# Kernel tuning notes

Hardware: AMD Instinct MI355X
Metric: run time of the kernel (lower is better)

## Reference

```python
import math
import jax, jax.numpy as jnp
from jax import lax

D_MODEL = 1024
BATCH = 4
SEQ = 8192
DEPTH = 2

GRID_W = 64
CTX_LEN = 256
Q_BLOCK = 128
ROPE_BASE = 10000.0
LN_EPS = 1e-6
RMS_EPS = 1e-6
DN_ALPHA = (2 * DEPTH) ** 0.25
DN_BETA = (8 * DEPTH) ** -0.25
FOURIER_GROUPS = 4
FOURIER_GROUP_DIM = D_MODEL // 8
FOURIER_WIDTH = FOURIER_GROUPS * FOURIER_GROUP_DIM
MLA_HEADS = 8
MLA_Q_LORA = D_MODEL // 4
MLA_KV_LORA = D_MODEL // 4
MLA_NOPE = 64
MLA_ROPE = 32
MLA_V = 64
MLA_SCALE = (MLA_NOPE + MLA_ROPE) ** -0.5
MLA_IN_WIDTH = FOURIER_WIDTH + MLA_Q_LORA + MLA_KV_LORA + MLA_ROPE
DIFF_HEADS = 8
DIFF_HEAD_DIM = 64
DIFF_QK_WIDTH = DIFF_HEADS * 2 * DIFF_HEAD_DIM
DIFF_V_WIDTH = DIFF_HEADS * 2 * DIFF_HEAD_DIM
DIFF_SCALE = DIFF_HEAD_DIM ** -0.5
FF_HIDDEN = int(math.ceil(8 * D_MODEL / 3 / 256)) * 256


def layer_norm(x, g=None, b=None):
    xf = x.astype(jnp.float32)
    mu = jnp.mean(xf, axis=-1, keepdims=True)
    var = jnp.mean(jnp.square(xf - mu), axis=-1, keepdims=True)
    y = (xf - mu) * lax.rsqrt(var + LN_EPS)
    if g is not None:
        y = y * g.astype(jnp.float32) + b.astype(jnp.float32)
    return y.astype(x.dtype)


def rms_norm(x, g):
    xf = x.astype(jnp.float32)
    y = xf * lax.rsqrt(jnp.mean(jnp.square(xf), axis=-1, keepdims=True) + RMS_EPS) * g.astype(jnp.float32)
    return y.astype(x.dtype)


def axial_rope(x, rows, cols):
    quarter = x.shape[-1] // 4
    inv = 1.0 / (ROPE_BASE ** (jnp.arange(quarter, dtype=jnp.float32) / quarter))
    bshape = (x.shape[1],) + (1,) * (x.ndim - 3) + (quarter,)
    xf = x.astype(jnp.float32)
    outs = []
    for pos, xh in ((rows, xf[..., :2 * quarter]), (cols, xf[..., 2 * quarter:])):
        ang = (pos.astype(jnp.float32)[:, None] * inv).reshape(bshape)
        cos, sin = jnp.cos(ang), jnp.sin(ang)
        x1, x2 = xh[..., :quarter], xh[..., quarter:]
        outs += [x1 * cos - x2 * sin, x1 * sin + x2 * cos]
    return jnp.concatenate(outs, axis=-1).astype(x.dtype)


def to_blocks(a):
    b, s = a.shape[0], a.shape[1]
    return jnp.moveaxis(a.reshape((b, s // Q_BLOCK, Q_BLOCK) + a.shape[2:]), 1, 0)


def from_blocks(o):
    nb, b, blk = o.shape[0], o.shape[1], o.shape[2]
    return jnp.moveaxis(o, 0, 1).reshape((b, nb * blk) + o.shape[3:])


def fourier_mix(u):
    b, n, _ = u.shape
    z = u.astype(jnp.float32).reshape(b, n, FOURIER_GROUPS, FOURIER_GROUP_DIM)
    z = jnp.fft.fft2(z, axes=(1, 3), norm='ortho').real
    return z.reshape(b, n, FOURIER_WIDTH).astype(u.dtype)


def mla_attend(qn, qr, kn, kr, v):
    s = jnp.einsum('bqhd,bkhd->bhqk', qn, kn) + jnp.einsum('bqhr,bkr->bhqk', qr, kr)
    p = jax.nn.softmax(s.astype(jnp.float32) * MLA_SCALE, axis=-1).astype(v.dtype)
    return jnp.einsum('bhqk,bkhd->bqhd', p, v)


def diff_attend(q, k, v, lam):
    s = jnp.einsum('bqhcd,bkhcd->bhcqk', q, k).astype(jnp.float32) * DIFF_SCALE
    p = jax.nn.softmax(s, axis=-1)
    a = (p[:, :, 0] - lam * p[:, :, 1]).astype(v.dtype)
    return jnp.einsum('bhqk,bkhe->bqhe', a, v)


def swiglu(h, w_gate, w_up, w_down):
    return (jax.nn.silu(h @ w_gate) * (h @ w_up)) @ w_down


def mixer_fourier_mla(h, hc, rows, cols, w_in, q_norm, w_uq, kv_norm, w_ukv, w_out, need_ctx):
    def project(z):
        b, n, _ = z.shape
        u = z @ w_in
        o1 = FOURIER_WIDTH
        o2 = o1 + MLA_Q_LORA
        o3 = o2 + MLA_KV_LORA
        f, cq, ckv, kr = u[..., :o1], u[..., o1:o2], u[..., o2:o3], u[..., o3:]
        q = (rms_norm(cq, q_norm) @ w_uq).reshape(b, n, MLA_HEADS, MLA_NOPE + MLA_ROPE)
        kv = (rms_norm(ckv, kv_norm) @ w_ukv).reshape(b, n, MLA_HEADS, MLA_NOPE + MLA_V)
        return f, q[..., :MLA_NOPE], q[..., MLA_NOPE:], kv[..., :MLA_NOPE], kv[..., MLA_NOPE:], kr

    b, s, _ = h.shape
    f, qn, qr, kn, v, kr = project(h)
    qr = axial_rope(qr, rows, cols)
    kr = axial_rope(kr, rows, cols)
    fc, qnc, qrc, knc, vc, krc = project(hc)
    kn_all = jnp.concatenate([knc, kn], axis=1)
    kr_all = jnp.concatenate([krc, kr], axis=1)
    v_all = jnp.concatenate([vc, v], axis=1)
    att = from_blocks(lax.map(lambda qb: mla_attend(qb[0], qb[1], kn_all, kr_all, v_all),
                              (to_blocks(qn), to_blocks(qr))))
    y = jnp.concatenate([fourier_mix(f), att.reshape(b, s, MLA_HEADS * MLA_V)], axis=-1) @ w_out
    yc = None
    if need_ctx:
        attc = mla_attend(qnc, qrc, knc, krc, vc)
        yc = jnp.concatenate([fourier_mix(fc), attc.reshape(b, hc.shape[1], MLA_HEADS * MLA_V)], axis=-1) @ w_out
    return y, yc


def mixer_diff(h, hc, rows, cols, w_in, lambda_q1, lambda_k1, lambda_q2, lambda_k2, subln, w_out,
               lambda_init, need_ctx):
    def project(z):
        b, n, _ = z.shape
        u = z @ w_in
        q = u[..., :DIFF_QK_WIDTH].reshape(b, n, DIFF_HEADS, 2, DIFF_HEAD_DIM)
        k = u[..., DIFF_QK_WIDTH:2 * DIFF_QK_WIDTH].reshape(b, n, DIFF_HEADS, 2, DIFF_HEAD_DIM)
        v = u[..., 2 * DIFF_QK_WIDTH:].reshape(b, n, DIFF_HEADS, 2 * DIFF_HEAD_DIM)
        return q, k, v

    def finish(o):
        b, n = o.shape[0], o.shape[1]
        o = rms_norm(o, subln) * (1.0 - lambda_init)
        return o.reshape(b, n, DIFF_V_WIDTH) @ w_out

    f32 = jnp.float32
    lam = (jnp.exp(jnp.sum(lambda_q1.astype(f32) * lambda_k1.astype(f32)))
           - jnp.exp(jnp.sum(lambda_q2.astype(f32) * lambda_k2.astype(f32))) + lambda_init)
    q, k, v = project(h)
    q = axial_rope(q, rows, cols)
    k = axial_rope(k, rows, cols)
    qc, kc, vc = project(hc)
    k_all = jnp.concatenate([kc, k], axis=1)
    v_all = jnp.concatenate([vc, v], axis=1)
    att = from_blocks(lax.map(lambda qb: diff_attend(qb, k_all, v_all, lam), to_blocks(q)))
    y = finish(att)
    yc = finish(diff_attend(qc, kc, vc, lam)) if need_ctx else None
    return y, yc


def setup_inputs(seed: int = 0) -> dict:
    key = jax.random.key(seed)
    ks = iter(jax.random.split(key, 48))

    def nrm(shape, scale):
        return jax.random.normal(next(ks), shape, jnp.float32) * scale

    def gain(n):
        return 1.0 + nrm((n,), 0.02)

    d = D_MODEL
    inp = {}
    inp['x'] = nrm((BATCH, SEQ, d), 1.0)
    inp['c'] = nrm((BATCH, d), 1.0)
    inp['ctx'] = nrm((BATCH, CTX_LEN, d), 1.0)
    inp['c_ctx'] = nrm((d,), 1.0)
    inp['l0_w_mod'] = nrm((d, 6 * d), 0.5 * d ** -0.5)
    inp['l0_b_mod'] = nrm((6 * d,), 0.02)
    inp['l0_w_in'] = nrm((d, MLA_IN_WIDTH), d ** -0.5)
    inp['l0_q_norm'] = gain(MLA_Q_LORA)
    inp['l0_w_uq'] = nrm((MLA_Q_LORA, MLA_HEADS * (MLA_NOPE + MLA_ROPE)), MLA_Q_LORA ** -0.5)
    inp['l0_kv_norm'] = gain(MLA_KV_LORA)
    inp['l0_w_ukv'] = nrm((MLA_KV_LORA, MLA_HEADS * (MLA_NOPE + MLA_V)), MLA_KV_LORA ** -0.5)
    inp['l0_w_out'] = nrm((FOURIER_WIDTH + MLA_HEADS * MLA_V, d), DN_BETA * (FOURIER_WIDTH + MLA_HEADS * MLA_V) ** -0.5)
    inp['l0_ln1_g'] = gain(d)
    inp['l0_ln1_b'] = nrm((d,), 0.02)
    inp['l0_w_gate'] = nrm((d, FF_HIDDEN), d ** -0.5)
    inp['l0_w_up'] = nrm((d, FF_HIDDEN), d ** -0.5)
    inp['l0_w_down'] = nrm((FF_HIDDEN, d), DN_BETA * FF_HIDDEN ** -0.5)
    inp['l0_ln2_g'] = gain(d)
    inp['l0_ln2_b'] = nrm((d,), 0.02)
    inp['l1_w_mod'] = nrm((d, 6 * d), 0.5 * d ** -0.5)
    inp['l1_b_mod'] = nrm((6 * d,), 0.02)
    inp['l1_w_in'] = nrm((d, 2 * DIFF_QK_WIDTH + DIFF_V_WIDTH), d ** -0.5)
    inp['l1_lambda_q1'] = nrm((DIFF_HEAD_DIM,), 0.1)
    inp['l1_lambda_k1'] = nrm((DIFF_HEAD_DIM,), 0.1)
    inp['l1_lambda_q2'] = nrm((DIFF_HEAD_DIM,), 0.1)
    inp['l1_lambda_k2'] = nrm((DIFF_HEAD_DIM,), 0.1)
    inp['l1_subln'] = gain(2 * DIFF_HEAD_DIM)
    inp['l1_w_out'] = nrm((DIFF_V_WIDTH, d), DN_BETA * DIFF_V_WIDTH ** -0.5)
    inp['l1_ln1_g'] = gain(d)
    inp['l1_ln1_b'] = nrm((d,), 0.02)
    inp['l1_w_gate'] = nrm((d, FF_HIDDEN), d ** -0.5)
    inp['l1_w_up'] = nrm((d, FF_HIDDEN), d ** -0.5)
    inp['l1_w_down'] = nrm((FF_HIDDEN, d), DN_BETA * FF_HIDDEN ** -0.5)
    inp['l1_ln2_g'] = gain(d)
    inp['l1_ln2_b'] = nrm((d,), 0.02)
    return inp


def reference(x, c, ctx, c_ctx,
              l0_w_mod, l0_b_mod, l0_w_in, l0_q_norm, l0_w_uq, l0_kv_norm, l0_w_ukv, l0_w_out,
              l0_ln1_g, l0_ln1_b, l0_w_gate, l0_w_up, l0_w_down, l0_ln2_g, l0_ln2_b,
              l1_w_mod, l1_b_mod, l1_w_in, l1_lambda_q1, l1_lambda_k1, l1_lambda_q2, l1_lambda_k2,
              l1_subln, l1_w_out, l1_ln1_g, l1_ln1_b, l1_w_gate, l1_w_up, l1_w_down, l1_ln2_g, l1_ln2_b):
    s = x.shape[1]
    ROWS = s // GRID_W
    rows = jnp.repeat(jnp.arange(ROWS, dtype=jnp.int32), GRID_W)
    cols = jnp.tile(jnp.arange(GRID_W, dtype=jnp.int32), ROWS)

    layers = [
        dict(w_mod=l0_w_mod, b_mod=l0_b_mod, ln1_g=l0_ln1_g, ln1_b=l0_ln1_b, w_gate=l0_w_gate,
             w_up=l0_w_up, w_down=l0_w_down, ln2_g=l0_ln2_g, ln2_b=l0_ln2_b,
             mix=(l0_w_in, l0_q_norm, l0_w_uq, l0_kv_norm, l0_w_ukv, l0_w_out)),
        dict(w_mod=l1_w_mod, b_mod=l1_b_mod, ln1_g=l1_ln1_g, ln1_b=l1_ln1_b, w_gate=l1_w_gate,
             w_up=l1_w_up, w_down=l1_w_down, ln2_g=l1_ln2_g, ln2_b=l1_ln2_b,
             mix=(l1_w_in, l1_lambda_q1, l1_lambda_k1, l1_lambda_q2, l1_lambda_k2, l1_subln, l1_w_out)),
    ]

    xc = ctx
    for i in range(DEPTH):
        p = layers[i]
        need_ctx = i < DEPTH - 1
        sh1, sc1, g1, sh2, sc2, g2 = jnp.split(jax.nn.silu(c)[:, None, :] @ p['w_mod'] + p['b_mod'], 6, axis=-1)
        csh1, csc1, cg1, csh2, csc2, cg2 = jnp.split(jax.nn.silu(c_ctx) @ p['w_mod'] + p['b_mod'], 6, axis=-1)
        h = layer_norm(x) * (1.0 + sc1) + sh1
        hc = layer_norm(xc) * (1.0 + csc1) + csh1
        if i % 2 == 0:
            y, yc = mixer_fourier_mla(h, hc, rows, cols, *p['mix'], need_ctx)
        else:
            lambda_init = 0.8 - 0.6 * math.exp(-0.3 * i)
            y, yc = mixer_diff(h, hc, rows, cols, *p['mix'], lambda_init, need_ctx)
        x = layer_norm(DN_ALPHA * x + g1 * y, p['ln1_g'], p['ln1_b'])
        h = layer_norm(x) * (1.0 + sc2) + sh2
        x = layer_norm(DN_ALPHA * x + g2 * swiglu(h, p['w_gate'], p['w_up'], p['w_down']), p['ln2_g'], p['ln2_b'])
        if need_ctx:
            xc = layer_norm(DN_ALPHA * xc + cg1 * yc, p['ln1_g'], p['ln1_b'])
# ... rest of the reference not shown
```

## Files before the change

kernel.hip:

```cpp
#include <hip/hip_runtime.h>
#include <hip/hip_cooperative_groups.h>
#include <cstdio>
#include <cstdint>
namespace cg = cooperative_groups;

#ifndef MK_MULTI
#define MK_MULTI 0
#endif

#define DI __device__ __forceinline__
#define LAS __attribute__((address_space(3)))
typedef unsigned short bf16_t;
typedef short bf16x8 __attribute__((ext_vector_type(8)));
typedef float f32x4 __attribute__((ext_vector_type(4)));
typedef float f32x2 __attribute__((ext_vector_type(2)));
typedef float f32x16 __attribute__((ext_vector_type(16)));
typedef unsigned u32x4 __attribute__((ext_vector_type(4)));
typedef unsigned u32x2 __attribute__((ext_vector_type(2)));
typedef __bf16 bf16x2_t __attribute__((ext_vector_type(2)));

constexpr int DM = 1024, NB = 4, SEQ = 8192, CTX = 256, TPB = SEQ + CTX  , ROWS = NB * TPB  , FF = 2816;
constexpr int NRT = ROWS / 256;
constexpr float LN_EPS = 1e-6f, RMS_EPS = 1e-6f;
constexpr float DN_ALPHA = 1.41421356237f;
constexpr float LOG2E = 1.4426950408889634f;
constexpr float MLA_QSCALE = 0.10206207261596577f * LOG2E;
constexpr float DIFF_QSCALE = 0.125f * LOG2E;
constexpr float LAMBDA_INIT = 0.35550906f;

constexpr size_t MiB = 1u << 20;
constexpr size_t WS_MOD = 0;
constexpr size_t WS_TAB16 = 256 * 1024;
constexpr size_t WS_TAB8 = WS_TAB16 + 16384;
constexpr size_t WS_BAR = 512 * 1024;
constexpr size_t WS_XC = 1 * MiB;
constexpr size_t WS_W = 5 * MiB;
constexpr size_t W_IN0 = WS_W;
constexpr size_t W_UQ = W_IN0 + 1280 * 1024 * 2;
constexpr size_t W_KN = W_UQ + 768 * 256 * 2;
constexpr size_t W_V0 = W_KN + 512 * 256 * 2;
constexpr size_t W_OUT0 = W_V0 + 512 * 256 * 2;
constexpr size_t W_GU0 = W_OUT0 + 1024 * 1024 * 2;
constexpr size_t W_D0 = W_GU0 + 5632 * 1024 * 2;
constexpr size_t W_QK1 = W_D0 + 1024 * 2816 * 2;
constexpr size_t W_V1 = W_QK1 + 2048 * 1024 * 2;
constexpr size_t W_OUT1 = W_V1 + 1024 * 1024 * 2;
constexpr size_t W_GU1 = W_OUT1 + 1024 * 1024 * 2;
constexpr size_t W_D1 = W_GU1 + 5632 * 1024 * 2;
constexpr size_t W_DC = W_D1 + 1024 * 2816 * 2;
constexpr size_t W_D256 = W_DC + 256 * 128 * 2;
constexpr size_t W_END = W_D256 + 256 * 512 * 2;
static_assert(W_END <= 56 * MiB, "weights region");
constexpr size_t WS_DN = 56 * MiB;
constexpr size_t WS_R2 = 184 * MiB;
constexpr size_t WS_R3 = 250 * MiB;
constexpr size_t WS_R4 = WS_R3 + (size_t)ROWS * 1280 * 2;
constexpr size_t WS_CQN = WS_R4, WS_CKVN = WS_R4 + (size_t)ROWS * 256 * 2;
constexpr size_t WS_R5 = WS_R4 + (size_t)ROWS * 512 * 2;
constexpr size_t WS_Q = WS_R5;
constexpr size_t WS_KN = WS_Q + (size_t)ROWS * 768 * 2;
constexpr size_t WS_KR = WS_KN + (size_t)ROWS * 512 * 2;
constexpr size_t WS_VT0 = WS_KR + (size_t)ROWS * 32 * 2;
constexpr size_t WS_END = WS_VT0 + (size_t)512 * ROWS * 2;
constexpr size_t WS_Y0 = WS_R5;
constexpr size_t WS_VT1 = WS_R3 + (size_t)ROWS * 2048 * 2;
static_assert(WS_END <= 512 * MiB, "workspace");
static_assert(WS_VT1 + (size_t)1024 * ROWS * 2 <= WS_END, "vt1");
static_assert(WS_R3 + (size_t)ROWS * FF * 2 <= WS_END, "hid");

DI int otid() { int t = threadIdx.x; asm volatile("" : "+v"(t)); return t; }
DI float wave_sum(float v) {
#pragma unroll
    for (int o = 1; o < 64; o <<= 1) v += __shfl_xor(v, o);
    return v;
}
DI unsigned cvtpk(float lo, float hi) { f32x2 v = {lo, hi}; bf16x2_t b = __builtin_convertvector(v, bf16x2_t); return __builtin_bit_cast(unsigned, b); }
DI float bf2f(unsigned short b) { return __uint_as_float(((unsigned)b) << 16); }
DI float bflo(unsigned w) { return __uint_as_float(w << 16); }
DI float bfhi(unsigned w) { return __uint_as_float(w & 0xffff0000u); }

namespace pg8 {
constexpr int BM = 256, BK = 64, HALF = 128, HTB = HALF * BK * 2, STAGE_BYTES = 8 * HTB, NXCD = 8, WGM = 8;
__host__ __device__ __forceinline__ int lds_byte(int r, int c) { const int st = (r >> 4) * 2 + (c >> 5), rr = r & 15, cc = c & 31, ob = rr * 64 + cc * 2; return st * 1024 + (ob ^ (((ob >> 9) & 1) << 5)); }
__host__ __device__ __forceinline__ void stage_rc(int b, int& R, int& C) { const int st = b / 1024, sb = b % 1024, swz = sb ^ (((sb >> 9) & 1) << 5); R = (st >> 1) * 16 + swz / 64; C = (st & 1) * 32 + (swz % 64) / 2; }
__host__ __device__ __forceinline__ int perm32(int rho) { const int n = rho >> 4, i = rho & 15; return 8 * (i >> 2) + 4 * n + (i & 3); }

struct Unit { int pm, pn, pb; };
struct Gemm {
    const bf16_t* A; const bf16_t* Bt; int nM, nN, nB, K, kseg;
    int a_rs, b_rs, a_seg, b_seg, a_bs, b_bs;
    int rot;
};
struct StaticOrder {
    int nM, nN, nwg, tot, G, c;
    DI void init(int nM_, int nN_, int nB_, int G_, int c_, int rot) { nM = nM_; nN = nN_; nwg = nM * nN; tot = nwg * nB_; G = G_; c = (c_ + G_ - (rot % G_)) % G_; }
    DI bool next(int i, Unit& u) const {
        const long L = (long)i * G + c; if (L >= tot) return false;
        u.pb = (int)(L / nwg); int wgid = (int)(L % nwg);
        { const int q = nwg / NXCD, r = nwg % NXCD, xcd = wgid % NXCD, off = wgid / NXCD; wgid = (xcd < r ? xcd * (q + 1) : r * (q + 1) + (xcd - r) * q) + off; }
        const int nig = WGM * nN, gid = wgid / nig, fm = gid * WGM, gsz = (nM - fm) < WGM ? (nM - fm) : WGM;
        u.pm = fm + ((wgid % nig) % gsz); u.pn = (wgid % nig) / gsz; return true;
    }
};

struct EpiStore {
    static constexpr bool PERM = true;
    bf16_t* O; int ldc, o_bs, ai_extra; float scale;
    DI void operator()(const f32x4 (&acc)[2][2][4][2], const Unit& u, int wr, int wc, int fr, int fq) const {
        const int row0 = u.pm * BM + wr * 64 + fr, col0 = u.pn * BM + wc * 32 + 8 * fq;
        bf16_t* base = O + (size_t)u.pb * o_bs;
#pragma unroll
        for (int ai = 0; ai < 2; ++ai)
#pragma unroll
            for (int m = 0; m < 4; ++m) { bf16_t* rowp = base + (size_t)(row0 + ai * HALF + m * 16) * ldc + (size_t)ai * ai_extra + col0;
#pragma unroll
                for (int bj = 0; bj < 2; ++bj) { const f32x4 v0 = acc[ai][bj][m][0] * scale, v1 = acc[ai][bj][m][1] * scale;
                    u32x4 w; w.x = cvtpk(v0[0], v0[1]); w.y = cvtpk(v0[2], v0[3]); w.z = cvtpk(v1[0], v1[1]); w.w = cvtpk(v1[2], v1[3]);
                    *(u32x4*)(rowp + bj * HALF) = w; } }
    }
};
struct EpiSwiglu {
    static constexpr bool PERM = true;
    bf16_t* O; int ldc;
    DI void operator()(const f32x4 (&acc)[2][2][4][2], const Unit& u, int wr, int wc, int fr, int fq) const {
        const int row0 = u.pm * BM + wr * 64 + fr, col0 = u.pn * HALF + wc * 32 + 8 * fq;
#pragma unroll
        for (int ai = 0; ai < 2; ++ai)
#pragma unroll
            for (int m = 0; m < 4; ++m) { bf16_t* rowp = O + (size_t)(row0 + ai * HALF + m * 16) * ldc + col0; float h[8];
#pragma unroll
                for (int n = 0; n < 2; ++n)
#pragma unroll
                    for (int i = 0; i < 4; ++i) { const float g = acc[ai][0][m][n][i], up = acc[ai][1][m][n][i];
                        h[n * 4 + i] = g * __builtin_amdgcn_rcpf(1.0f + __builtin_amdgcn_exp2f(-g * LOG2E)) * up; }
                u32x4 w; w.x = cvtpk(h[0], h[1]); w.y = cvtpk(h[2], h[3]); w.z = cvtpk(h[4], h[5]); w.w = cvtpk(h[6], h[7]);
                *(u32x4*)rowp = w; }
    }
};
template <int MODE> struct EpiRope {
    static constexpr bool PERM = false;
    bf16_t* O; int ldc; float qscale; int q_tiles, rope_from; const f32x2* tab;
    DI void operator()(const f32x4 (&acc)[2][2][4][2], const Unit& u, int wr, int wc, int fr, int fq) const {
        const float sc = u.pn < q_tiles ? qscale : 1.0f; const bool rope_tile = u.pn >= rope_from;
        const int col0 = u.pn * BM + wc * 32 + 4 * fq;
#pragma unroll
        for (int ai = 0; ai < 2; ++ai)
#pragma unroll
            for (int m = 0; m < 4; ++m) {
                const int row = u.pm * BM + ai * HALF + wr * 64 + m * 16 + fr; const int j = row % TPB; const int t = j - CTX;
                f32x4 cs0 = {1.f, 0.f, 1.f, 0.f}, cs1 = {1.f, 0.f, 1.f, 0.f};
                if (rope_tile && t >= 0) {
                    int pos, f0;
                    if (MODE == 16) { pos = (wc & 1) ? (t & 63) : (t >> 6); f0 = 4 * fq; } else { pos = (fq >> 1) ? (t & 63) : (t >> 6); f0 = 4 * (fq & 1); }
                    const f32x4* tp = (const f32x4*)(tab + pos * MODE + f0); cs0 = tp[0]; cs1 = tp[1];
// ... 300 lines not shown
        int base = 0;
#pragma unroll
        for (int j = 0; j < 12; ++j) { const int items = (jK[j] / 64) * (jN[j] / 32);
            for (int it = gw; it < items; it += NGW) transpose_item(a.in[jin[j]], jK[j], jN[j], j, ws, scr, it, lane);
            base += items; }
        u32x4 z = {0u, 0u, 0u, 0u};
        for (long i = gt; i < (1280 - 1056) * 1024 / 8; i += NGT) ((u32x4*)((bf16_t*)(ws + W_IN0) + (size_t)1056 * 1024))[i] = z;
    }
    {
        const float sc = 0.011048543456039806f;
        for (long i = gt; i < (long)4096 * 2048; i += NGT) { const int k = (int)(i >> 11), c8 = (int)(i & 2047) * 8; const int part = c8 >> 13, n0 = c8 & 8191; float v[8];
#pragma unroll
            for (int e = 0; e < 8; ++e) { const float ph = (float)((k * (n0 + e)) & 8191) * (1.0f / 8192.0f); v[e] = (part ? __builtin_amdgcn_sinf(ph) : __builtin_amdgcn_cosf(ph)) * sc; }
            u32x4 o; o.x = cvtpk(v[0], v[1]); o.y = cvtpk(v[2], v[3]); o.z = cvtpk(v[4], v[5]); o.w = cvtpk(v[6], v[7]);
            *(u32x4*)((bf16_t*)(ws + WS_DN) + (size_t)k * 16384 + c8) = o; }
        for (long i = gt; i < 256 * 512; i += NGT) { const int k = (int)(i >> 9), c = (int)(i & 511), part = c >> 8, n = c & 255; const float ph = (float)((k * n) & 255) * (1.0f / 256.0f);
            const float v = (part ? __builtin_amdgcn_sinf(ph) : __builtin_amdgcn_cosf(ph)) * 0.0625f; ((bf16_t*)(ws + W_D256))[i] = (bf16_t)(cvtpk(v, 0.f) & 0xffffu); }
        for (long i = gt; i < 256 * 128; i += NGT) { const int rr = (int)(i >> 7), c = (int)(i & 127), part = rr >> 7, l = rr & 127; const float ph = (float)((l * c) & 127) * (1.0f / 128.0f);
            const float v = (part ? -__builtin_amdgcn_sinf(ph) : __builtin_amdgcn_cosf(ph)) * 0.08838834764831845f; ((bf16_t*)(ws + W_DC))[i] = (bf16_t)(cvtpk(v, 0.f) & 0xffffu); }
        for (long i = gt; i < 128 * 16; i += NGT) { const int pos = (int)(i >> 4), f = (int)(i & 15); const float inv = 1.0f / powf(10000.0f, (float)f / 16.0f); const float ang = (float)pos * inv;
            ((f32x2*)(ws + WS_TAB16))[i] = (f32x2){cosf(ang), sinf(ang)}; }
        for (long i = gt; i < 128 * 8; i += NGT) { const int pos = (int)(i >> 3), f = (int)(i & 7); const float inv = 1.0f / powf(10000.0f, (float)f / 8.0f); const float ang = (float)pos * inv;
            ((f32x2*)(ws + WS_TAB8))[i] = (f32x2){cosf(ang), sinf(ang)}; }
    }
    {
        LAS float* red = (LAS float*)lds;
        for (int it = blockIdx.x; it < 2 * 96; it += G) {
            __syncthreads();
            const int layer = it / 96, n = (it % 96) * 64 + lane; const float* w = a.in[layer ? I1_WMOD : I0_WMOD]; const float* bm = a.in[layer ? I1_BMOD : I0_BMOD];
            float acc[5] = {0.f, 0.f, 0.f, 0.f, 0.f};
            for (int kk = 0; kk < 128; ++kk) { const int k = wave * 128 + kk; const float wv = w[(size_t)k * 6144 + n];
#pragma unroll
                for (int cls = 0; cls < 5; ++cls) { const float cv = cls < 4 ? a.in[I_C][cls * 1024 + k] : a.in[I_CCTX][k]; const float sl = cv / (1.0f + __expf(-cv)); acc[cls] += sl * wv; } }
#pragma unroll
            for (int cls = 0; cls < 5; ++cls) red[(wave * 5 + cls) * 64 + lane] = acc[cls];
            __syncthreads();
            if (tid < 320) { const int cls = tid >> 6, l = tid & 63; float s = 0.f;
#pragma unroll
                for (int w8 = 0; w8 < 8; ++w8) s += red[(w8 * 5 + cls) * 64 + l];
                const int nn = (it % 96) * 64 + l; ((float*)(ws + WS_MOD))[(size_t)(layer * 5 + cls) * 6144 + nn] = s + bm[nn]; }
        }
        __syncthreads();
    }
}

struct RowPass {
    const float* xl; const float* xc;
    float* ol; float* oc;
    const bf16_t* Y;
    const float* mod;
    int gate_off; const float* lng; const float* lnb;
    const float* mod2; int sc_off, sh_off;
    bf16_t* H;
};
DI void ln_stats(const f32x4 (&v)[4], float& mean, float& rstd) {
    float s = 0.f;
#pragma unroll
    for (int j = 0; j < 4; ++j) s += (v[j][0] + v[j][1]) + (v[j][2] + v[j][3]);
    mean = wave_sum(s) * (1.0f / DM); float q = 0.f;
#pragma unroll
    for (int j = 0; j < 4; ++j) { const f32x4 d = v[j] - mean; q += (d[0] * d[0] + d[1] * d[1]) + (d[2] * d[2] + d[3] * d[3]); }
    rstd = 1.0f / sqrtf(wave_sum(q) * (1.0f / DM) + LN_EPS);
}
DI void row_pass(const RowPass& P, int m, int lane) {
    const int b = m / TPB, j = m % TPB; const bool isctx = j < CTX; const int cls = isctx ? 4 : b;
    const size_t xoff = isctx ? (size_t)(b * CTX + j) * DM : (size_t)(b * SEQ + j - CTX) * DM;
    const float* xs = (isctx ? P.xc : P.xl) + xoff; float* xd = isctx ? P.oc : P.ol;
    f32x4 v[4];
#pragma unroll
    for (int jj = 0; jj < 4; ++jj) v[jj] = *(const f32x4*)(xs + 4 * lane + 256 * jj);
    if (P.Y) {
        const float* gate = P.mod + (size_t)cls * 6144 + P.gate_off;
#pragma unroll
        for (int jj = 0; jj < 4; ++jj) { const int c0 = 4 * lane + 256 * jj; const u32x2 yw = *(const u32x2*)(P.Y + (size_t)m * DM + c0); const f32x4 g = *(const f32x4*)(gate + c0);
            v[jj][0] = DN_ALPHA * v[jj][0] + g[0] * bflo(yw.x); v[jj][1] = DN_ALPHA * v[jj][1] + g[1] * bfhi(yw.x);
            v[jj][2] = DN_ALPHA * v[jj][2] + g[2] * bflo(yw.y); v[jj][3] = DN_ALPHA * v[jj][3] + g[3] * bfhi(yw.y); }
        float mean, rstd; ln_stats(v, mean, rstd);
#pragma unroll
        for (int jj = 0; jj < 4; ++jj) { const int c0 = 4 * lane + 256 * jj; const f32x4 g = *(const f32x4*)(P.lng + c0), bb = *(const f32x4*)(P.lnb + c0); v[jj] = (v[jj] - mean) * rstd * g + bb; }
        if (xd) {
#pragma unroll
            for (int jj = 0; jj < 4; ++jj) *(f32x4*)(xd + xoff + 4 * lane + 256 * jj) = v[jj];
        }
    }
    if (P.H) {
        float mean, rstd; ln_stats(v, mean, rstd);
        const float* sc = P.mod2 + (size_t)cls * 6144 + P.sc_off; const float* sh = P.mod2 + (size_t)cls * 6144 + P.sh_off;
#pragma unroll
        for (int jj = 0; jj < 4; ++jj) { const int c0 = 4 * lane + 256 * jj; const f32x4 s1 = *(const f32x4*)(sc + c0), s0 = *(const f32x4*)(sh + c0);
            const f32x4 hh = (v[jj] - mean) * rstd * (s1 + 1.0f) + s0; u32x2 w; w.x = cvtpk(hh[0], hh[1]); w.y = cvtpk(hh[2], hh[3]);
            *(u32x2*)(P.H + (size_t)m * DM + c0) = w; }
    }
}
DI void p3_row(const Args& a, int m, int lane) {
    unsigned char* ws = a.ws; const bf16_t* U = (const bf16_t*)(ws + WS_R3) + (size_t)m * 1280;
    const u32x2 qw = *(const u32x2*)(U + 512 + 4 * lane), kw = *(const u32x2*)(U + 768 + 4 * lane);
    float q[4] = {bflo(qw.x), bfhi(qw.x), bflo(qw.y), bfhi(qw.y)}, k[4] = {bflo(kw.x), bfhi(kw.x), bflo(kw.y), bfhi(kw.y)};
    const float qs = wave_sum(q[0] * q[0] + q[1] * q[1] + q[2] * q[2] + q[3] * q[3]), ks = wave_sum(k[0] * k[0] + k[1] * k[1] + k[2] * k[2] + k[3] * k[3]);
    const float qr = 1.0f / sqrtf(qs * (1.0f / 256.0f) + RMS_EPS), kr_ = 1.0f / sqrtf(ks * (1.0f / 256.0f) + RMS_EPS);
    const f32x4 qg = *(const f32x4*)(a.in[I0_QN] + 4 * lane), kg = *(const f32x4*)(a.in[I0_KVN] + 4 * lane);
    u32x2 w; w.x = cvtpk(q[0] * qr * qg[0], q[1] * qr * qg[1]); w.y = cvtpk(q[2] * qr * qg[2], q[3] * qr * qg[3]);
    *(u32x2*)((bf16_t*)(ws + WS_CQN) + (size_t)m * 256 + 4 * lane) = w;
    w.x = cvtpk(k[0] * kr_ * kg[0], k[1] * kr_ * kg[1]); w.y = cvtpk(k[2] * kr_ * kg[2], k[3] * kr_ * kg[3]);
    *(u32x2*)((bf16_t*)(ws + WS_CKVN) + (size_t)m * 256 + 4 * lane) = w;
    const int d = lane & 31, t = d >> 3, f = d & 7; const float val = bf2f(U[1024 + d]); const float par = __shfl_xor(val, 8);
    const int j = m % TPB, tt = j - CTX; float outv = val;
    if (tt >= 0) { const int pos = (t < 2) ? (tt >> 6) : (tt & 63); const f32x2 cs = ((const f32x2*)(ws + WS_TAB8))[pos * 8 + f];
        outv = (t & 1) ? (par * cs[1] + val * cs[0]) : (val * cs[0] - par * cs[1]); }
    if (lane < 32) ((bf16_t*)(ws + WS_KR))[(size_t)m * 32 + 16 * (t & 1) + 8 * (t >> 1) + f] = (bf16_t)(cvtpk(outv, 0.f) & 0xffffu);
}
DI void mirror_items(const Args& a, int gw, int NGW, int lane) {
    unsigned char* ws = a.ws; bf16_t* MIX = (bf16_t*)(ws + WS_R3); const bf16_t* At = (const bf16_t*)(ws + WS_R2);
    for (int it = gw; it < NB * 512; it += NGW) { const int b = it >> 9, ch = it & 511; const bf16_t* src = At + (size_t)ch * ROWS + b * TPB + CTX; float s = 0.f;
        for (int i = 0; i < 16; ++i) { const u32x4 w = *(const u32x4*)(src + (i * 64 + lane) * 8);
            s += (bflo(w.x) - bfhi(w.x)) + (bflo(w.y) - bfhi(w.y)) + (bflo(w.z) - bfhi(w.z)) + (bflo(w.w) - bfhi(w.w)); }
        s = wave_sum(s) * 0.011048543456039806f;
        if (lane == 0) MIX[(size_t)(b * TPB + CTX + 4096) * DM + ch] = (bf16_t)(cvtpk(s, 0.f) & 0xffffu); }
    for (int it = gw; it < NB * 4095; it += NGW) { const int b = it / 4095, k = 1 + it % 4095;
        const bf16_t* src = MIX + (size_t)(b * TPB + CTX + k) * DM; bf16_t* dst = MIX + (size_t)(b * TPB + CTX + 8192 - k) * DM;
        const int g = lane >> 4, l0 = 8 * (lane & 15); unsigned short e[8];
#pragma unroll
        for (int i = 0; i < 8; ++i) e[i] = src[g * 128 + ((128 - (l0 + i)) & 127)];
        u32x4 w; w.x = e[0] | ((unsigned)e[1] << 16); w.y = e[2] | ((unsigned)e[3] << 16); w.z = e[4] | ((unsigned)e[5] << 16); w.w = e[6] | ((unsigned)e[7] << 16);
        *(u32x4*)(dst + g * 128 + l0) = w; }
}

DI bool attn_unit_map(int L, int nunits_big, int& bh, int& qb) {
    if (L < nunits_big) { const int i = L >> 8, c = L & 255; bh = 4 * (c & 7) + i; qb = 1 + (c >> 3); return true; }
    bh = L - nunits_big; qb = 0; return bh < 32;
}
DI void attn_mla_unit(const Args& a, LAS unsigned char* lds, int bh, int qb) {
    unsigned char* ws = a.ws; const int tid = otid(), lane = tid & 63, wave = tid >> 6, r = lane & 31, h = lane >> 5;
    const int b = bh >> 3, hd = bh & 7; const int m = b * TPB + qb * 256 + wave * 32 + r;
    const bf16_t* Q = (const bf16_t*)(ws + WS_Q) + (size_t)m * 768;
    const bf16_t* KN = (const bf16_t*)(ws + WS_KN) + (size_t)(b * TPB) * 512 + hd * 64;
    const bf16_t* KR = (const bf16_t*)(ws + WS_KR) + (size_t)(b * TPB) * 32;
    const bf16_t* VT = (const bf16_t*)(ws + WS_VT0) + (size_t)(hd * 64) * ROWS + b * TPB;
    f32x16 o[2]; float l;
    attn_core<64, 32, 64>(o, l, lds, Q + hd * 64, Q + 512 + hd * 32, KN, 512, KR, 32, VT, ROWS, qb == 0 ? CTX / 64 : TPB / 64);
    const float il = 1.0f / l; bf16_t* dst = (bf16_t*)(ws + WS_R3) + (size_t)m * DM + 512 + hd * 64;
#pragma unroll
    for (int blk = 0; blk < 2; ++blk)
#pragma unroll
        for (int g = 0; g < 4; ++g) { u32x2 w; w.x = cvtpk(o[blk][4 * g] * il, o[blk][4 * g + 1] * il); w.y = cvtpk(o[blk][4 * g + 2] * il, o[blk][4 * g + 3] * il);
            *(u32x2*)(dst + 32 * blk + 8 * g + 4 * h) = w; }
}
DI void attn_diff_unit(const Args& a, LAS unsigned char* lds, int bh, int qb, float lam) {
    unsigned char* ws = a.ws; const int tid = otid(), lane = tid & 63, wave = tid >> 6, r = lane & 31, h = lane >> 5;
    const int b = bh >> 3, hd = bh & 7; const int m = b * TPB + qb * 256 + wave * 32 + r;
    const bf16_t* QK = (const bf16_t*)(ws + WS_R3);
    const bf16_t* VT = (const bf16_t*)(ws + WS_VT1) + (size_t)(hd * 128) * ROWS + b * TPB;
    LAS unsigned* stash = (LAS unsigned*)(lds + 55296) + wave * 2048 + lane;
    f32x16 o[4]; float l;
    {
        const bf16_t* q = QK + (size_t)m * 2048 + (hd * 2) * 64; const bf16_t* k = QK + (size_t)(b * TPB) * 2048 + 1024 + (hd * 2) * 64;
        attn_core<64, 0, 128>(o, l, lds, q, q, k, 2048, k, 2048, VT, ROWS, TPB / 64);
        const float il = 1.0f / l;
#pragma unroll
        for (int blk = 0; blk < 4; ++blk)
#pragma unroll
            for (int i = 0; i < 8; ++i) stash[(blk * 8 + i) * 64] = cvtpk(o[blk][2 * i] * il, o[blk][2 * i + 1] * il);
    }
    {
        const bf16_t* q = QK + (size_t)m * 2048 + (hd * 2 + 1) * 64; const bf16_t* k = QK + (size_t)(b * TPB) * 2048 + 1024 + (hd * 2 + 1) * 64;
        attn_core<64, 0, 128>(o, l, lds, q, q, k, 2048, k, 2048, VT, ROWS, TPB / 64);
    }
    const float il = lam / l; float ss = 0.f;
#pragma unroll
    for (int blk = 0; blk < 4; ++blk)
#pragma unroll
        for (int i = 0; i < 8; ++i) { const unsigned aw = stash[(blk * 8 + i) * 64]; const float x0 = bflo(aw) - o[blk][2 * i] * il, x1 = bfhi(aw) - o[blk][2 * i + 1] * il; o[blk][2 * i] = x0; o[blk][2 * i + 1] = x1; ss += x0 * x0 + x1 * x1; }
    ss += __shfl_xor(ss, 32);
    const float rn = (1.0f - LAMBDA_INIT) / sqrtf(ss * (1.0f / 128.0f) + RMS_EPS);
    const float* sub = a.in[I1_SUBLN]; bf16_t* dst = (bf16_t*)(ws + WS_R2) + (size_t)m * DM + hd * 128;
#pragma unroll
    for (int blk = 0; blk < 4; ++blk)
#pragma unroll
        for (int g = 0; g < 4; ++g) { const int d0 = 32 * blk + 8 * g + 4 * h; const f32x4 sg = *(const f32x4*)(sub + d0);
            u32x2 w; w.x = cvtpk(o[blk][4 * g] * rn * sg[0], o[blk][4 * g + 1] * rn * sg[1]); w.y = cvtpk(o[blk][4 * g + 2] * rn * sg[2], o[blk][4 * g + 3] * rn * sg[3]);
            *(u32x2*)(dst + d0) = w; }
}

constexpr int NPHASES = 18;
constexpr int LDS_BYTES = 147456;
struct GOp { int kind; pg8::Gemm g; bf16_t* O; int ldc, o_bs, ai_extra; float scale; int q_tiles, rope_from; };

DI bool get_gemm(int ph, int sub, const Args& a, GOp& op) {
    unsigned char* ws = a.ws;
    bf16_t* R2 = (bf16_t*)(ws + WS_R2); bf16_t* R3 = (bf16_t*)(ws + WS_R3);
    op.kind = 0; op.o_bs = 0; op.ai_extra = 0; op.scale = 1.0f; op.q_tiles = 0; op.rope_from = 0;
    pg8::Gemm& g = op.g; g.nB = 1; g.a_bs = 0; g.b_bs = 0; g.rot = 0; g.a_seg = 0; g.b_seg = 0;
#define SETK(k_) do { g.K = (k_); g.kseg = (k_) / 64; g.a_seg = (k_); g.b_seg = (k_); } while (0)
    switch (ph * 8 + sub) {
    case 2 * 8 + 0:
        g.A = R2; g.a_rs = 1024; g.nM = NRT; g.Bt = (const bf16_t*)(ws + W_IN0); g.b_rs = 1024; g.nN = 5; SETK(1024); op.O = R3; op.ldc = 1280; return true;
    case 3 * 8 + 0:
        g.A = (const bf16_t*)(ws + W_DC); g.a_rs = 128; g.nM = 1; g.Bt = R3; g.b_rs = 1280; g.nN = NRT; g.nB = 4; g.b_bs = 128; SETK(128);
        op.O = R2; op.ldc = ROWS; op.o_bs = 128 * ROWS; op.ai_extra = 384 * ROWS; return true;
    case 4 * 8 + 0:
        op.kind = 1; g.A = (const bf16_t*)(ws + WS_CQN); g.a_rs = 256; g.nM = NRT; g.Bt = (const bf16_t*)(ws + W_UQ); g.b_rs = 256; g.nN = 3; SETK(256);
        op.O = (bf16_t*)(ws + WS_Q); op.ldc = 768; op.scale = MLA_QSCALE; op.q_tiles = 3; op.rope_from = 2; return true;
    case 4 * 8 + 1:
        g.A = (const bf16_t*)(ws + WS_CKVN); g.a_rs = 256; g.nM = NRT; g.Bt = (const bf16_t*)(ws + W_KN); g.b_rs = 256; g.nN = 2; SETK(256); g.rot = 140;
        op.O = (bf16_t*)(ws + WS_KN); op.ldc = 512; return true;
    case 4 * 8 + 2:
        g.A = (const bf16_t*)(ws + W_V0); g.a_rs = 256; g.nM = 2; g.Bt = (const bf16_t*)(ws + WS_CKVN); g.b_rs = 256; g.nN = NRT; SETK(256); g.rot = 148;
        op.O = (bf16_t*)(ws + WS_VT0); op.ldc = ROWS; return true;
    case 4 * 8 + 3:
        g.A = (const bf16_t*)(ws + WS_DN); g.a_rs = 16384; g.nM = 16; g.Bt = R2 + CTX; g.b_rs = ROWS; g.nN = 2; g.nB = 4; g.b_bs = TPB; g.K = 16384; g.kseg = 128; g.a_seg = 8192; g.b_seg = 512 * ROWS; g.rot = 156;
        op.O = R3 + (size_t)CTX * DM; op.ldc = DM; op.o_bs = TPB * DM; return true;
    case 4 * 8 + 4:
        g.A = (const bf16_t*)(ws + W_D256); g.a_rs = 512; g.nM = 1; g.Bt = R2; g.b_rs = ROWS; g.nN = 2; g.nB = 4; g.b_bs = TPB; g.K = 512; g.kseg = 4; g.a_seg = 256; g.b_seg = 512 * ROWS; g.rot = 28;
        op.O = R3; op.ldc = DM; op.o_bs = TPB * DM; return true;
    case 6 * 8 + 0:
        g.A = R3; g.a_rs = 1024; g.nM = NRT; g.Bt = (const bf16_t*)(ws + W_OUT0); g.b_rs = 1024; g.nN = 4; SETK(1024); op.O = (bf16_t*)(ws + WS_Y0); op.ldc = DM; return true;
    case 8 * 8 + 0: case 15 * 8 + 0:
        op.kind = 3; g.A = R2; g.a_rs = 1024; g.nM = NRT; g.Bt = (const bf16_t*)(ws + (ph == 8 ? W_GU0 : W_GU1)); g.b_rs = 1024; g.nN = 22; SETK(1024); op.O = R3; op.ldc = FF; return true;
    case 9 * 8 + 0: case 16 * 8 + 0:
        g.A = R3; g.a_rs = FF; g.nM = NRT; g.Bt = (const bf16_t*)(ws + (ph == 9 ? W_D0 : W_D1)); g.b_rs = FF; g.nN = 4; SETK(FF); op.O = R2; op.ldc = DM; return true;
    case 11 * 8 + 0:
        op.kind = 2; g.A = R2; g.a_rs = 1024; g.nM = NRT; g.Bt = (const bf16_t*)(ws + W_QK1); g.b_rs = 1024; g.nN = 8; SETK(1024);
        op.O = R3; op.ldc = 2048; op.scale = DIFF_QSCALE; op.q_tiles = 4; op.rope_from = 0; return true;
    case 11 * 8 + 1:
        g.A = (const bf16_t*)(ws + W_V1); g.a_rs = 1024; g.nM = 4; g.Bt = R2; g.b_rs = 1024; g.nN = NRT; SETK(1024); g.rot = 32;
        op.O = (bf16_t*)(ws + WS_VT1); op.ldc = ROWS; return true;
    case 13 * 8 + 0:
        g.A = R2; g.a_rs = 1024; g.nM = NRT; g.Bt = (const bf16_t*)(ws + W_OUT1); g.b_rs = 1024; g.nN = 4; SETK(1024); op.O = R3; op.ldc = DM; return true;
    default: return false;
    }
#undef SETK
}

DI bool get_rowpass(int ph, const Args& a, RowPass& P) {
    unsigned char* ws = a.ws; const float* MOD0 = (const float*)(ws + WS_MOD); const float* MOD1 = MOD0 + 5 * 6144;
    float* XC = (float*)(ws + WS_XC); bf16_t* R2 = (bf16_t*)(ws + WS_R2);
    switch (ph) {
    case 1:  P = RowPass{a.in[I_X], a.in[I_CTX], nullptr, nullptr, nullptr, MOD0, 0, nullptr, nullptr, MOD0, 1024, 0, R2}; return true;
    case 7:  P = RowPass{a.in[I_X], a.in[I_CTX], a.out, XC, (const bf16_t*)(ws + WS_Y0), MOD0, 2048, a.in[I0_LN1G], a.in[I0_LN1B], MOD0, 4096, 3072, R2}; return true;
    case 10: P = RowPass{a.out, XC, a.out, XC, R2, MOD0, 5120, a.in[I0_LN2G], a.in[I0_LN2B], MOD1, 1024, 0, R2}; return true;
    case 14: P = RowPass{a.out, XC, a.out, XC, (const bf16_t*)(ws + WS_R3), MOD1, 2048, a.in[I1_LN1G], a.in[I1_LN1B], MOD1, 4096, 3072, R2}; return true;
    case 17: P = RowPass{a.out, XC, a.out, XC, R2, MOD1, 5120, a.in[I1_LN2G], a.in[I1_LN2B], MOD1, 0, 0, nullptr}; return true;
    default: return false;
    }
}

__global__ void __launch_bounds__(512, 2) fwd_kernel(Args a) {
    extern __shared__ __attribute__((aligned(16))) unsigned char lds_raw[];
    LAS unsigned char* lds = (LAS unsigned char*)lds_raw;
    const int G = gridDim.x;
    volatile LAS unsigned* bst = (volatile LAS unsigned*)(lds + LDS_BYTES - 64);
    if (threadIdx.x < 2) bst[threadIdx.x] = 0u;
    __syncthreads();
    XcdBarrier xbar = xcd_barrier_post((unsigned*)(a.ws + WS_BAR), bst);
    for (int ph = a.ph_lo; ph < a.ph_hi; ++ph) {
        const int tid = otid(), lane = tid & 63, wave = __builtin_amdgcn_readfirstlane(tid >> 6);
        const int gw = blockIdx.x * 8 + wave, NGW = G * 8;
#ifndef NO_PRO
        if (ph == 0) prologue(a, lds);
#endif
        RowPass P;
        if (get_rowpass(ph, a, P)) { for (int m = gw; m < ROWS; m += NGW) row_pass(P, m, lane); }
        if (ph == 3) { for (int m = gw; m < ROWS; m += NGW) p3_row(a, m, lane); }
#ifndef NO_MLA
        if (ph == 5) {
            mirror_items(a, gw, NGW, lane);
            for (int L = blockIdx.x; ; L += G) { int bh, qb; if (!attn_unit_map(L, 1024, bh, qb)) break; attn_mla_unit(a, lds, bh, qb); }
        }
#endif
#ifndef NO_DIFF
        if (ph == 12) {
            const float p1 = wave_sum(a.in[I1_LQ1][lane] * a.in[I1_LK1][lane]), p2 = wave_sum(a.in[I1_LQ2][lane] * a.in[I1_LK2][lane]);
            const float lam = expf(p1) - expf(p2) + LAMBDA_INIT;
            for (int L = blockIdx.x; L < 1024; L += G) { int bh, qb; attn_unit_map(L, 1024, bh, qb); attn_diff_unit(a, lds, bh, qb, lam); }
        }
#endif
#ifndef NO_GEMM
        for (int sub = 0; sub < 8; ++sub) {
            GOp op; if (!get_gemm(ph, sub, a, op)) break;
            pg8::StaticOrder S; S.init(op.g.nM, op.g.nN, op.g.nB, G, (int)blockIdx.x, op.g.rot);
            if (op.kind == 0) { pg8::EpiStore E{op.O, op.ldc, op.o_bs, op.ai_extra, op.scale}; pg8::gemm_phase(lds, op.g, S, E); }
            else if (op.kind == 1) { pg8::EpiRope<8> E{op.O, op.ldc, op.scale, op.q_tiles, op.rope_from, (const f32x2*)(a.ws + WS_TAB8)}; pg8::gemm_phase(lds, op.g, S, E); }
            else if (op.kind == 2) { pg8::EpiRope<16> E{op.O, op.ldc, op.scale, op.q_tiles, op.rope_from, (const f32x2*)(a.ws + WS_TAB16)}; pg8::gemm_phase(lds, op.g, S, E); }
            else { pg8::EpiSwiglu E{op.O, op.ldc}; pg8::gemm_phase(lds, op.g, S, E); }
        }
#endif
        if (ph + 1 < a.ph_hi) { if (ph == a.ph_lo) { __threadfence(); cg::this_grid().sync(); } else xcd_barrier(xbar); }
    }
}

extern "C" void kernel_launch(void* const* d_in, const int* in_sizes, int n_in, void* d_out, int out_size, void* d_ws, size_t ws_size, hipStream_t stream) {
    static int grid = 0;
    if (grid == 0) {
        if (n_in != 35 || ws_size < WS_END) { fprintf(stderr, "kernel_launch: unexpected n_in %d / ws %zu (need %zu)\n", n_in, ws_size, (size_t)WS_END); grid = -1; return; }
        int dev = 0, cus = 0, per_cu = 0;
        hipGetDevice(&dev); hipDeviceGetAttribute(&cus, hipDeviceAttributeMultiprocessorCount, dev);
        hipFuncSetAttribute((const void*)fwd_kernel, hipFuncAttributeMaxDynamicSharedMemorySize, LDS_BYTES);
        hipOccupancyMaxActiveBlocksPerMultiprocessor(&per_cu, (const void*)fwd_kernel, 512, LDS_BYTES);
        if (per_cu < 1) { fprintf(stderr, "kernel_launch: occupancy query says %d blocks/CU\n", per_cu); per_cu = 1; }
        (void)hipGetLastError();
        grid = cus * 1;
    }
    if (grid < 0) return;
    Args a{};
    for (int i = 0; i < 35; ++i) a.in[i] = (const float*)d_in[i];
    a.out = (float*)d_out; a.ws = (unsigned char*)d_ws;
#if MK_MULTI
    for (int ph = 0; ph < NPHASES; ++ph) { a.ph_lo = ph; a.ph_hi = ph + 1; hipLaunchKernelGGL(fwd_kernel, dim3(grid), dim3(512), LDS_BYTES, stream, a); }
#else
    a.ph_lo = 0; a.ph_hi = NPHASES;
    hipMemsetAsync((char*)d_ws + WS_BAR, 0, 16384, stream);
    void* args[] = {&a};
    hipError_t e = hipLaunchCooperativeKernel((const void*)fwd_kernel, dim3(grid), dim3(512), args, LDS_BYTES, stream);
    if (e != hipSuccess) fprintf(stderr, "cooperative launch failed: %s (grid %d)\n", hipGetErrorString(e), grid);
#endif
}
```

Baseline: 5.698 ms.

## Skip dead context rows in last layer and fold DFT via even/odd symmetry

In the final (odd) layer the context stream is never used, so the out-projection, SwiGLU gate-up and down GEMMs and the row passes now skip the 256 context rows of each batch by remapping tile indices past them. Separately, the Fourier mixer's large DFT GEMM is split into two half-K GEMMs. One produces the even part into the normal output and the other produces the odd part into a new scratch buffer. A mirror pass then forms sum and difference to fill both halves of the sequence, replacing the earlier element-reversal copy. This cuts redundant GEMM work at the cost of an extra buffer and an extra pass over it.

```diff
diff --git a/kernel.hip b/kernel.hip
--- a/kernel.hip
+++ b/kernel.hip
@@ -63,6 +63,8 @@
 constexpr size_t WS_VT0 = WS_KR + (size_t)ROWS * 32 * 2;
 constexpr size_t WS_END = WS_VT0 + (size_t)512 * ROWS * 2;
 constexpr size_t WS_Y0 = WS_R5;
+constexpr size_t WS_PS = WS_R3 + (size_t)ROWS * DM * 2;
+static_assert(WS_PS + (size_t)4 * 4096 * 512 * 2 <= WS_R4, "ps");
 constexpr size_t WS_VT1 = WS_R3 + (size_t)ROWS * 2048 * 2;
 static_assert(WS_END <= 512 * MiB, "workspace");
 static_assert(WS_VT1 + (size_t)1024 * ROWS * 2 <= WS_END, "vt1");
@@ -89,17 +91,17 @@
 struct Gemm {
     const bf16_t* A; const bf16_t* Bt; int nM, nN, nB, K, kseg;
     int a_rs, b_rs, a_seg, b_seg, a_bs, b_bs;
-    int rot;
+    int rot, skipctx;
 };
 struct StaticOrder {
-    int nM, nN, nwg, tot, G, c;
-    DI void init(int nM_, int nN_, int nB_, int G_, int c_, int rot) { nM = nM_; nN = nN_; nwg = nM * nN; tot = nwg * nB_; G = G_; c = (c_ + G_ - (rot % G_)) % G_; }
+    int nM, nN, nwg, tot, G, c, skipctx;
+    DI void init(int nM_, int nN_, int nB_, int G_, int c_, int rot, int skip) { skipctx = skip; nM = nM_; nN = nN_; nwg = nM * nN; tot = nwg * nB_; G = G_; c = (c_ + G_ - (rot % G_)) % G_; }
     DI bool next(int i, Unit& u) const {
         const long L = (long)i * G + c; if (L >= tot) return false;
         u.pb = (int)(L / nwg); int wgid = (int)(L % nwg);
         { const int q = nwg / NXCD, r = nwg % NXCD, xcd = wgid % NXCD, off = wgid / NXCD; wgid = (xcd < r ? xcd * (q + 1) : r * (q + 1) + (xcd - r) * q) + off; }
         const int nig = WGM * nN, gid = wgid / nig, fm = gid * WGM, gsz = (nM - fm) < WGM ? (nM - fm) : WGM;
-        u.pm = fm + ((wgid % nig) % gsz); u.pn = (wgid % nig) / gsz; return true;
+        u.pm = fm + ((wgid % nig) % gsz); u.pn = (wgid % nig) / gsz; if (skipctx) u.pm += (u.pm >> 5) + 1; return true;
     }
 };
 
@@ -506,6 +508,7 @@
     int gate_off; const float* lng; const float* lnb;
     const float* mod2; int sc_off, sh_off;
     bf16_t* H;
+    int skipctx;
 };
 DI void ln_stats(const f32x4 (&v)[4], float& mean, float& rstd) {
     float s = 0.f;
@@ -518,6 +521,7 @@
 }
 DI void row_pass(const RowPass& P, int m, int lane) {
     const int b = m / TPB, j = m % TPB; const bool isctx = j < CTX; const int cls = isctx ? 4 : b;
+    if (P.skipctx && isctx) return;
     const size_t xoff = isctx ? (size_t)(b * CTX + j) * DM : (size_t)(b * SEQ + j - CTX) * DM;
     const float* xs = (isctx ? P.xc : P.xl) + xoff; float* xd = isctx ? P.oc : P.ol;
     f32x4 v[4];
@@ -570,13 +574,16 @@
             s += (bflo(w.x) - bfhi(w.x)) + (bflo(w.y) - bfhi(w.y)) + (bflo(w.z) - bfhi(w.z)) + (bflo(w.w) - bfhi(w.w)); }
         s = wave_sum(s) * 0.011048543456039806f;
         if (lane == 0) MIX[(size_t)(b * TPB + CTX + 4096) * DM + ch] = (bf16_t)(cvtpk(s, 0.f) & 0xffffu); }
-    for (int it = gw; it < NB * 4095; it += NGW) { const int b = it / 4095, k = 1 + it % 4095;
-        const bf16_t* src = MIX + (size_t)(b * TPB + CTX + k) * DM; bf16_t* dst = MIX + (size_t)(b * TPB + CTX + 8192 - k) * DM;
-        const int g = lane >> 4, l0 = 8 * (lane & 15); unsigned short e[8];
-#pragma unroll
-        for (int i = 0; i < 8; ++i) e[i] = src[g * 128 + ((128 - (l0 + i)) & 127)];
-        u32x4 w; w.x = e[0] | ((unsigned)e[1] << 16); w.y = e[2] | ((unsigned)e[3] << 16); w.z = e[4] | ((unsigned)e[5] << 16); w.w = e[6] | ((unsigned)e[7] << 16);
-        *(u32x4*)(dst + g * 128 + l0) = w; }
+    const bf16_t* PS = (const bf16_t*)(ws + WS_PS);
+    for (int it = gw; it < NB * 4096; it += NGW) { const int b = it >> 12, k = it & 4095;
+        bf16_t* src = MIX + (size_t)(b * TPB + CTX + k) * DM + 8 * lane; const u32x4 pc = *(const u32x4*)src; const u32x4 ps = *(const u32x4*)(PS + ((size_t)(b * 4096 + k)) * 512 + 8 * lane);
+        u32x4 sm, df;
+        sm.x = cvtpk(bflo(pc.x) + bflo(ps.x), bfhi(pc.x) + bfhi(ps.x)); df.x = cvtpk(bflo(pc.x) - bflo(ps.x), bfhi(pc.x) - bfhi(ps.x));
+        sm.y = cvtpk(bflo(pc.y) + bflo(ps.y), bfhi(pc.y) + bfhi(ps.y)); df.y = cvtpk(bflo(pc.y) - bflo(ps.y), bfhi(pc.y) - bfhi(ps.y));
+        sm.z = cvtpk(bflo(pc.z) + bflo(ps.z), bfhi(pc.z) + bfhi(ps.z)); df.z = cvtpk(bflo(pc.z) - bflo(ps.z), bfhi(pc.z) - bfhi(ps.z));
+        sm.w = cvtpk(bflo(pc.w) + bflo(ps.w), bfhi(pc.w) + bfhi(ps.w)); df.w = cvtpk(bflo(pc.w) - bflo(ps.w), bfhi(pc.w) - bfhi(ps.w));
+        *(u32x4*)src = sm;
+        if (k >= 1) *(u32x4*)(MIX + (size_t)(b * TPB + CTX + 8192 - k) * DM + 8 * lane) = df; }
 }
 
 DI bool attn_unit_map(int L, int nunits_big, int& bh, int& qb) {
@@ -643,7 +650,7 @@
     unsigned char* ws = a.ws;
     bf16_t* R2 = (bf16_t*)(ws + WS_R2); bf16_t* R3 = (bf16_t*)(ws + WS_R3);
     op.kind = 0; op.o_bs = 0; op.ai_extra = 0; op.scale = 1.0f; op.q_tiles = 0; op.rope_from = 0;
-    pg8::Gemm& g = op.g; g.nB = 1; g.a_bs = 0; g.b_bs = 0; g.rot = 0; g.a_seg = 0; g.b_seg = 0;
+    pg8::Gemm& g = op.g; g.nB = 1; g.a_bs = 0; g.b_bs = 0; g.rot = 0; g.a_seg = 0; g.b_seg = 0; g.skipctx = 0;
 #define SETK(k_) do { g.K = (k_); g.kseg = (k_) / 64; g.a_seg = (k_); g.b_seg = (k_); } while (0)
     switch (ph * 8 + sub) {
     case 2 * 8 + 0:
@@ -661,17 +668,20 @@
         g.A = (const bf16_t*)(ws + W_V0); g.a_rs = 256; g.nM = 2; g.Bt = (const bf16_t*)(ws + WS_CKVN); g.b_rs = 256; g.nN = NRT; SETK(256); g.rot = 148;
         op.O = (bf16_t*)(ws + WS_VT0); op.ldc = ROWS; return true;
     case 4 * 8 + 3:
-        g.A = (const bf16_t*)(ws + WS_DN); g.a_rs = 16384; g.nM = 16; g.Bt = R2 + CTX; g.b_rs = ROWS; g.nN = 2; g.nB = 4; g.b_bs = TPB; g.K = 16384; g.kseg = 128; g.a_seg = 8192; g.b_seg = 512 * ROWS; g.rot = 156;
+        g.A = (const bf16_t*)(ws + WS_DN); g.a_rs = 16384; g.nM = 16; g.Bt = R2 + CTX; g.b_rs = ROWS; g.nN = 2; g.nB = 4; g.b_bs = TPB; SETK(8192); g.rot = 152;
         op.O = R3 + (size_t)CTX * DM; op.ldc = DM; op.o_bs = TPB * DM; return true;
     case 4 * 8 + 4:
-        g.A = (const bf16_t*)(ws + W_D256); g.a_rs = 512; g.nM = 1; g.Bt = R2; g.b_rs = ROWS; g.nN = 2; g.nB = 4; g.b_bs = TPB; g.K = 512; g.kseg = 4; g.a_seg = 256; g.b_seg = 512 * ROWS; g.rot = 28;
+        g.A = (const bf16_t*)(ws + WS_DN) + 8192; g.a_rs = 16384; g.nM = 16; g.Bt = R2 + CTX + (size_t)512 * ROWS; g.b_rs = ROWS; g.nN = 2; g.nB = 4; g.b_bs = TPB; SETK(8192); g.rot = 24;
+        op.O = (bf16_t*)(ws + WS_PS); op.ldc = 512; op.o_bs = 4096 * 512; return true;
+    case 4 * 8 + 5:
+        g.A = (const bf16_t*)(ws + W_D256); g.a_rs = 512; g.nM = 1; g.Bt = R2; g.b_rs = ROWS; g.nN = 2; g.nB = 4; g.b_bs = TPB; g.K = 512; g.kseg = 4; g.a_seg = 256; g.b_seg = 512 * ROWS; g.rot = 0;
         op.O = R3; op.ldc = DM; op.o_bs = TPB * DM; return true;
     case 6 * 8 + 0:
         g.A = R3; g.a_rs = 1024; g.nM = NRT; g.Bt = (const bf16_t*)(ws + W_OUT0); g.b_rs = 1024; g.nN = 4; SETK(1024); op.O = (bf16_t*)(ws + WS_Y0); op.ldc = DM; return true;
     case 8 * 8 + 0: case 15 * 8 + 0:
-        op.kind = 3; g.A = R2; g.a_rs = 1024; g.nM = NRT; g.Bt = (const bf16_t*)(ws + (ph == 8 ? W_GU0 : W_GU1)); g.b_rs = 1024; g.nN = 22; SETK(1024); op.O = R3; op.ldc = FF; return true;
+        op.kind = 3; g.A = R2; g.a_rs = 1024; g.nM = (ph == 8 ? NRT : 128); g.skipctx = (ph != 8); g.Bt = (const bf16_t*)(ws + (ph == 8 ? W_GU0 : W_GU1)); g.b_rs = 1024; g.nN = 22; SETK(1024); op.O = R3; op.ldc = FF; return true;
     case 9 * 8 + 0: case 16 * 8 + 0:
-        g.A = R3; g.a_rs = FF; g.nM = NRT; g.Bt = (const bf16_t*)(ws + (ph == 9 ? W_D0 : W_D1)); g.b_rs = FF; g.nN = 4; SETK(FF); op.O = R2; op.ldc = DM; return true;
+        g.A = R3; g.a_rs = FF; g.nM = (ph == 9 ? NRT : 128); g.skipctx = (ph != 9); g.Bt = (const bf16_t*)(ws + (ph == 9 ? W_D0 : W_D1)); g.b_rs = FF; g.nN = 4; SETK(FF); op.O = R2; op.ldc = DM; return true;
     case 11 * 8 + 0:
         op.kind = 2; g.A = R2; g.a_rs = 1024; g.nM = NRT; g.Bt = (const bf16_t*)(ws + W_QK1); g.b_rs = 1024; g.nN = 8; SETK(1024);
         op.O = R3; op.ldc = 2048; op.scale = DIFF_QSCALE; op.q_tiles = 4; op.rope_from = 0; return true;
@@ -679,7 +689,7 @@
         g.A = (const bf16_t*)(ws + W_V1); g.a_rs = 1024; g.nM = 4; g.Bt = R2; g.b_rs = 1024; g.nN = NRT; SETK(1024); g.rot = 32;
         op.O = (bf16_t*)(ws + WS_VT1); op.ldc = ROWS; return true;
     case 13 * 8 + 0:
-        g.A = R2; g.a_rs = 1024; g.nM = NRT; g.Bt = (const bf16_t*)(ws + W_OUT1); g.b_rs = 1024; g.nN = 4; SETK(1024); op.O = R3; op.ldc = DM; return true;
+        g.A = R2; g.a_rs = 1024; g.nM = 128; g.skipctx = 1; g.Bt = (const bf16_t*)(ws + W_OUT1); g.b_rs = 1024; g.nN = 4; SETK(1024); op.O = R3; op.ldc = DM; return true;
     default: return false;
     }
 #undef SETK
@@ -689,11 +699,11 @@
     unsigned char* ws = a.ws; const float* MOD0 = (const float*)(ws + WS_MOD); const float* MOD1 = MOD0 + 5 * 6144;
     float* XC = (float*)(ws + WS_XC); bf16_t* R2 = (bf16_t*)(ws + WS_R2);
     switch (ph) {
-    case 1:  P = RowPass{a.in[I_X], a.in[I_CTX], nullptr, nullptr, nullptr, MOD0, 0, nullptr, nullptr, MOD0, 1024, 0, R2}; return true;
-    case 7:  P = RowPass{a.in[I_X], a.in[I_CTX], a.out, XC, (const bf16_t*)(ws + WS_Y0), MOD0, 2048, a.in[I0_LN1G], a.in[I0_LN1B], MOD0, 4096, 3072, R2}; return true;
-    case 10: P = RowPass{a.out, XC, a.out, XC, R2, MOD0, 5120, a.in[I0_LN2G], a.in[I0_LN2B], MOD1, 1024, 0, R2}; return true;
-    case 14: P = RowPass{a.out, XC, a.out, XC, (const bf16_t*)(ws + WS_R3), MOD1, 2048, a.in[I1_LN1G], a.in[I1_LN1B], MOD1, 4096, 3072, R2}; return true;
-    case 17: P = RowPass{a.out, XC, a.out, XC, R2, MOD1, 5120, a.in[I1_LN2G], a.in[I1_LN2B], MOD1, 0, 0, nullptr}; return true;
+    case 1:  P = RowPass{a.in[I_X], a.in[I_CTX], nullptr, nullptr, nullptr, MOD0, 0, nullptr, nullptr, MOD0, 1024, 0, R2, 0}; return true;
+    case 7:  P = RowPass{a.in[I_X], a.in[I_CTX], a.out, XC, (const bf16_t*)(ws + WS_Y0), MOD0, 2048, a.in[I0_LN1G], a.in[I0_LN1B], MOD0, 4096, 3072, R2, 0}; return true;
+    case 10: P = RowPass{a.out, XC, a.out, XC, R2, MOD0, 5120, a.in[I0_LN2G], a.in[I0_LN2B], MOD1, 1024, 0, R2, 0}; return true;
+    case 14: P = RowPass{a.out, XC, a.out, XC, (const bf16_t*)(ws + WS_R3), MOD1, 2048, a.in[I1_LN1G], a.in[I1_LN1B], MOD1, 4096, 3072, R2, 1}; return true;
+    case 17: P = RowPass{a.out, XC, a.out, XC, R2, MOD1, 5120, a.in[I1_LN2G], a.in[I1_LN2B], MOD1, 0, 0, nullptr, 1}; return true;
     default: return false;
     }
 }
@@ -731,7 +741,7 @@
 #ifndef NO_GEMM
         for (int sub = 0; sub < 8; ++sub) {
             GOp op; if (!get_gemm(ph, sub, a, op)) break;
-            pg8::StaticOrder S; S.init(op.g.nM, op.g.nN, op.g.nB, G, (int)blockIdx.x, op.g.rot);
+            pg8::StaticOrder S; S.init(op.g.nM, op.g.nN, op.g.nB, G, (int)blockIdx.x, op.g.rot, op.g.skipctx);
             if (op.kind == 0) { pg8::EpiStore E{op.O, op.ldc, op.o_bs, op.ai_extra, op.scale}; pg8::gemm_phase(lds, op.g, S, E); }
             else if (op.kind == 1) { pg8::EpiRope<8> E{op.O, op.ldc, op.scale, op.q_tiles, op.rope_from, (const f32x2*)(a.ws + WS_TAB8)}; pg8::gemm_phase(lds, op.g, S, E); }
             else if (op.kind == 2) { pg8::EpiRope<16> E{op.O, op.ldc, op.scale, op.q_tiles, op.rope_from, (const f32x2*)(a.ws + WS_TAB16)}; pg8::gemm_phase(lds, op.g, S, E); }
```

Result: faster. 5.517 ms (-3.2%).
